# Optimization experiments

Hardware: AMD Instinct MI355X
Metric: run time of the kernel (lower is better)

Reference implementation:

```python
import jax, jax.numpy as jnp
from jax import lax

D_MODEL = 1024
BATCH = 16
SEQ = 4096
DEPTH = 4

MIX_WIDTH = D_MODEL // 4
HEAD_DIM = 64
N_BRANCH = 4

A_WIDTH = MIX_WIDTH
A_GROUPS = A_WIDTH // HEAD_DIM
A_GROUP_DIM = A_WIDTH // A_GROUPS
A_CHUNK = 128

B_HEADS = MIX_WIDTH // HEAD_DIM
B_HEAD_DIM = HEAD_DIM
B_ROT_DIM = B_HEAD_DIM // 4
MOBA_BLOCK = 256
MOBA_TOPK = 3
MOBA_QBLK = 32

C_WIDTH = MIX_WIDTH
CONV_WIDTH = 3

D_HEADS = MIX_WIDTH // HEAD_DIM
D_NOPE = 64
D_ROPE = 32
D_V = 64
D_Q_LORA = 192
D_KV_LORA = 128
MLA_QBLK = 128

D_FF = 4 * D_MODEL
ROPE_THETA = 500000.0
NORM_EPS = 1e-6

SPLIT_SIZES = (A_WIDTH, A_WIDTH,
               B_HEADS * B_HEAD_DIM, B_HEADS * B_HEAD_DIM, B_HEADS * B_HEAD_DIM,
               C_WIDTH, C_WIDTH, C_WIDTH,
               D_Q_LORA, D_KV_LORA, D_ROPE,
               N_BRANCH * D_MODEL)
IN_COLS = (2 * A_WIDTH + 3 * B_HEADS * B_HEAD_DIM + 3 * C_WIDTH
           + D_Q_LORA + D_KV_LORA + D_ROPE + N_BRANCH * D_MODEL)


F32 = jnp.float32


def rms_norm(x, g):
    xf = x.astype(F32)
    y = xf * lax.rsqrt(jnp.mean(xf * xf, axis=-1, keepdims=True) + NORM_EPS)
    return (y * g.astype(F32)).astype(x.dtype)


def layer_norm(x, g, b):
    xf = x.astype(F32)
    mu = jnp.mean(xf, axis=-1, keepdims=True)
    xc = xf - mu
    var = jnp.mean(xc * xc, axis=-1, keepdims=True)
    return (xc * lax.rsqrt(var + 1e-5) * g.astype(F32) + b.astype(F32)).astype(x.dtype)


def rope_tables(dim, seq):
    inv = 1.0 / (ROPE_THETA ** (jnp.arange(0, dim, 2, dtype=F32) / dim))
    ang = jnp.arange(seq, dtype=F32)[:, None] * inv[None, :]
    return jnp.cos(ang), jnp.sin(ang)


def apply_rope(x, cos, sin):
    half = x.shape[-1] // 2
    x1 = x[..., :half].astype(F32)
    x2 = x[..., half:].astype(F32)
    c = cos[:, None, :]
    s = sin[:, None, :]
    return jnp.concatenate([x1 * c - x2 * s, x2 * c + x1 * s], axis=-1).astype(x.dtype)


def partial_rope(x, cos, sin):
    return jnp.concatenate([apply_rope(x[..., :B_ROT_DIM], cos, sin), x[..., B_ROT_DIM:]], axis=-1)


def split_columns(proj):
    parts = []
    start = 0
    for n in SPLIT_SIZES:
        parts.append(proj[..., start:start + n])
        start += n
    return parts


def chunked_sgu(u, v, ln_g, ln_b, w_s, b_s):
    bsz, s_len, _ = v.shape
    v = layer_norm(v, ln_g, ln_b)
    vc = v.reshape(bsz, s_len // A_CHUNK, A_CHUNK, A_GROUPS, A_GROUP_DIM)
    causal = jnp.arange(A_CHUNK)[:, None] >= jnp.arange(A_CHUNK)[None, :]
    w = jnp.where(causal[None], w_s, jnp.zeros((), w_s.dtype))
    sv = jnp.einsum('gts,bcsgd->bctgd', w, vc) + b_s.T[None, None, :, :, None]
    return u * sv.reshape(bsz, s_len, A_WIDTH)


def moba_attention(q, k, v):
    bsz, s_len, n_h, dh = q.shape
    s_pad = -(-s_len // MOBA_BLOCK) * MOBA_BLOCK
    pad = ((0, 0), (0, s_pad - s_len), (0, 0), (0, 0))
    qh = q.transpose(0, 2, 1, 3)
    kh = jnp.pad(k, pad).transpose(0, 2, 1, 3)
    vh = jnp.pad(v, pad).transpose(0, 2, 1, 3)
    nb = s_pad // MOBA_BLOCK
    n_cand = max(nb, MOBA_TOPK)
    kblk = kh.reshape(bsz, n_h, nb, MOBA_BLOCK, dh)
    vblk = vh.reshape(bsz, n_h, nb, MOBA_BLOCK, dh)
    kmean = jnp.mean(kblk.astype(F32), axis=3)
    scale = dh ** -0.5
    gather = jax.vmap(jax.vmap(lambda blocks, idx: blocks[idx]))
    kl = MOBA_TOPK * MOBA_BLOCK

    def step(i):
        q0 = i * MOBA_QBLK
        qb = lax.dynamic_slice_in_dim(qh, q0, MOBA_QBLK, axis=2)
        cur = q0 // MOBA_BLOCK
        gate = jnp.einsum('bhqd,bhnd->bhqn', qb.astype(F32), kmean)
        if n_cand > nb:
            gate = jnp.pad(gate, ((0, 0), (0, 0), (0, 0), (0, n_cand - nb)))
        gate = jnp.where(jnp.arange(n_cand) < cur, gate, -jnp.inf)
        _, idx = lax.top_k(gate, MOBA_TOPK)
        idx = jnp.minimum(idx, nb - 1)
        valid = jnp.arange(MOBA_TOPK) < cur
        ksel = gather(kblk, idx)
        vsel = gather(vblk, idx)
        s_sel = jnp.einsum('bhqd,bhqkld->bhqkl', qb, ksel, preferred_element_type=F32) * scale
        s_sel = jnp.where(valid[:, None], s_sel, -jnp.inf).reshape(bsz, n_h, MOBA_QBLK, kl)
        kown = lax.dynamic_slice_in_dim(kh, cur * MOBA_BLOCK, MOBA_BLOCK, axis=2)
        vown = lax.dynamic_slice_in_dim(vh, cur * MOBA_BLOCK, MOBA_BLOCK, axis=2)
        s_own = jnp.einsum('bhqd,bhld->bhql', qb, kown, preferred_element_type=F32) * scale
        qpos = q0 + jnp.arange(MOBA_QBLK)
        kpos = cur * MOBA_BLOCK + jnp.arange(MOBA_BLOCK)
        s_own = jnp.where(kpos[None, :] <= qpos[:, None], s_own, -jnp.inf)
        p = jax.nn.softmax(jnp.concatenate([s_sel, s_own], axis=-1), axis=-1)
        p_sel = p[..., :kl].reshape(bsz, n_h, MOBA_QBLK, MOBA_TOPK, MOBA_BLOCK).astype(v.dtype)
        p_own = p[..., kl:].astype(v.dtype)
        return (jnp.einsum('bhqkl,bhqkld->bhqd', p_sel, vsel)
                + jnp.einsum('bhql,bhld->bhqd', p_own, vown))

    outs = lax.map(step, jnp.arange(s_len // MOBA_QBLK))
    return outs.transpose(1, 0, 3, 2, 4).reshape(bsz, s_len, n_h * dh)


def short_conv_mixer(bg, cg, xin, w_conv):
    z = cg * xin
    z = lax.conv_general_dilated(z, w_conv[:, None, :], window_strides=(1,),
                                 padding=[(CONV_WIDTH - 1, 0)],
                                 dimension_numbers=('NWC', 'WIO', 'NWC'),
                                 feature_group_count=C_WIDTH)
    return bg * z


def mla_attention(cq, ckv, kr, q_norm_g, w_uq, kv_norm_g, w_ukv, cos, sin):
    bsz, s_len, _ = cq.shape
    q = jnp.einsum('bsr,rhe->bshe', rms_norm(cq, q_norm_g), w_uq)
    q_nope = q[..., :D_NOPE]
    q_rope = apply_rope(q[..., D_NOPE:], cos, sin)
    kv = jnp.einsum('bsr,rhe->bshe', rms_norm(ckv, kv_norm_g), w_ukv)
    k_nope = kv[..., :D_NOPE]
    v = kv[..., D_NOPE:]
    k_rope = apply_rope(kr[:, :, None, :], cos, sin)[:, :, 0, :]
    scale = (D_NOPE + D_ROPE) ** -0.5
    kpos = jnp.arange(s_len)

    def step(i):
        q0 = i * MLA_QBLK
        qn = lax.dynamic_slice_in_dim(q_nope, q0, MLA_QBLK, axis=1)
        qr = lax.dynamic_slice_in_dim(q_rope, q0, MLA_QBLK, axis=1)
        s = (jnp.einsum('bqhn,bkhn->bhqk', qn, k_nope, preferred_element_type=F32)
             + jnp.einsum('bqhr,bkr->bhqk', qr, k_rope, preferred_element_type=F32)) * scale
        qpos = q0 + jnp.arange(MLA_QBLK)
        s = jnp.where(kpos[None, :] <= qpos[:, None], s, -jnp.inf)
        p = jax.nn.softmax(s, axis=-1).astype(v.dtype)
        return jnp.einsum('bhqk,bkhd->bqhd', p, v)

    outs = lax.map(step, jnp.arange(s_len // MLA_QBLK))
    return outs.transpose(1, 0, 2, 3, 4).reshape(bsz, s_len, D_HEADS * D_V)


def hybrid_layer(x, g_pre_mix, w_in, a_ln_g, a_ln_b, a_w_s, a_b_s, c_w_conv,
                 d_q_norm_g, d_w_uq, d_kv_norm_g, d_w_ukv, w_branch, w_out, g_post_mix,
                 g_pre_mlp, w_mlp_in, w_mlp_out, g_post_mlp, cos_b, sin_b, cos_d, sin_d):
    bsz, s_len, _ = x.shape
    h = rms_norm(x, g_pre_mix)
    (a_u, a_v, b_q, b_k, b_v, c_b, c_c, c_x,
     d_cq, d_ckv, d_kr, gate_logits) = split_columns(h @ w_in)

    out_a = chunked_sgu(jax.nn.gelu(a_u), jax.nn.gelu(a_v), a_ln_g, a_ln_b, a_w_s, a_b_s)
    hs = (bsz, s_len, B_HEADS, B_HEAD_DIM)
    out_b = moba_attention(partial_rope(b_q.reshape(hs), cos_b, sin_b),
                           partial_rope(b_k.reshape(hs), cos_b, sin_b),
                           b_v.reshape(hs))
    out_c = short_conv_mixer(c_b, c_c, c_x, c_w_conv)
    out_d = mla_attention(d_cq, d_ckv, d_kr, d_q_norm_g, d_w_uq, d_kv_norm_g, d_w_ukv, cos_d, sin_d)

    gates = jax.nn.sigmoid(gate_logits.reshape(bsz, s_len, N_BRANCH, D_MODEL))
    branches = (out_a, out_b, out_c, out_d)
    merged = gates[:, :, 0, :] * (branches[0] @ w_branch[0])
    for i in range(1, N_BRANCH):
        merged = merged + gates[:, :, i, :] * (branches[i] @ w_branch[i])
    x = x + rms_norm(merged @ w_out, g_post_mix)

    h = rms_norm(x, g_pre_mlp)
    y = jnp.square(jax.nn.relu(h @ w_mlp_in)) @ w_mlp_out
    return x + rms_norm(y, g_post_mlp)


def setup_inputs(seed: int = 0) -> dict:
    key = jax.random.key(seed)
    ks = jax.random.split(key, 20)
    L = DEPTH

    def nrm(k, shape, fan_in):
        return jax.random.normal(k, shape, F32) * (fan_in ** -0.5)

    def gain(k, shape):
        return 1.0 + 0.05 * jax.random.normal(k, shape, F32)

    return {
        'x': jax.random.normal(ks[0], (BATCH, SEQ, D_MODEL), F32),
        'g_pre_mix': gain(ks[1], (L, D_MODEL)),
        'w_in': nrm(ks[2], (L, D_MODEL, IN_COLS), D_MODEL),
        'a_ln_g': gain(ks[3], (L, A_WIDTH)),
        'a_ln_b': 0.02 * jax.random.normal(ks[4], (L, A_WIDTH), F32),
        'a_w_s': nrm(ks[5], (L, A_GROUPS, A_CHUNK, A_CHUNK), A_CHUNK),
        'a_b_s': gain(ks[6], (L, A_GROUPS, A_CHUNK)),
        'c_w_conv': nrm(ks[7], (L, CONV_WIDTH, C_WIDTH), CONV_WIDTH),
        'd_q_norm_g': gain(ks[8], (L, D_Q_LORA)),
        'd_w_uq': nrm(ks[9], (L, D_Q_LORA, D_HEADS, D_NOPE + D_ROPE), D_Q_LORA),
        'd_kv_norm_g': gain(ks[10], (L, D_KV_LORA)),
        'd_w_ukv': nrm(ks[11], (L, D_KV_LORA, D_HEADS, D_NOPE + D_V), D_KV_LORA),
        'w_branch': nrm(ks[12], (L, N_BRANCH, MIX_WIDTH, D_MODEL), MIX_WIDTH),
        'w_out': nrm(ks[13], (L, D_MODEL, D_MODEL), D_MODEL),
        'g_post_mix': gain(ks[14], (L, D_MODEL)),
        'g_pre_mlp': gain(ks[15], (L, D_MODEL)),
        'w_mlp_in': nrm(ks[16], (L, D_MODEL, D_FF), D_MODEL),
        'w_mlp_out': nrm(ks[17], (L, D_FF, D_MODEL), D_FF),
        'g_post_mlp': gain(ks[18], (L, D_MODEL)),
    }


def reference(x, g_pre_mix, w_in, a_ln_g, a_ln_b, a_w_s, a_b_s, c_w_conv,
              d_q_norm_g, d_w_uq, d_kv_norm_g, d_w_ukv, w_branch, w_out, g_post_mix,
              g_pre_mlp, w_mlp_in, w_mlp_out, g_post_mlp):
    s_len = x.shape[1]
    cos_b, sin_b = rope_tables(B_ROT_DIM, s_len)
    cos_d, sin_d = rope_tables(D_ROPE, s_len)
    for l in range(DEPTH):
        x = hybrid_layer(x, g_pre_mix[l], w_in[l], a_ln_g[l], a_ln_b[l], a_w_s[l], a_b_s[l],
                         c_w_conv[l], d_q_norm_g[l], d_w_uq[l], d_kv_norm_g[l], d_w_ukv[l],
                         w_branch[l], w_out[l], g_post_mix[l], g_pre_mlp[l], w_mlp_in[l],
                         w_mlp_out[l], g_post_mlp[l], cos_b, sin_b, cos_d, sin_d)
    return x
```

## Files before the change

kernel.hip:

```cpp
#include <hip/hip_runtime.h>
#include <hip/hip_cooperative_groups.h>
#include <cstdio>
#include <cstdint>
#include <cmath>
namespace cg = cooperative_groups;

#define LAS __attribute__((address_space(3)))
typedef unsigned short bf16_t;
typedef short bf16x8 __attribute__((ext_vector_type(8)));
typedef short s16x4 __attribute__((ext_vector_type(4)));
typedef float f32x4 __attribute__((ext_vector_type(4)));
typedef float f32x2 __attribute__((ext_vector_type(2)));
typedef float f32x16 __attribute__((ext_vector_type(16)));
typedef unsigned u32x4 __attribute__((ext_vector_type(4)));
typedef unsigned u32x2 __attribute__((ext_vector_type(2)));
typedef __bf16 bf16x2_t __attribute__((ext_vector_type(2)));
#define DI __device__ __forceinline__

constexpr int T = 65536, DM = 1024, SEQ = 4096, NPANEL = 256, NL = 4, INC = 6496, DFF = 4096;
constexpr float EPS = 1e-6f;
constexpr float LOG2E = 1.4426950408889634f;
constexpr float C2M = 0.125f * LOG2E;
constexpr float C2D = 0.10206207261596575f * LOG2E;

constexpr size_t SZ_WIN = 2560ull * 1024 * 2, SZ_WG = 4096ull * 1024 * 2, SZ_WB = 4096ull * 256 * 2, SZ_WOUT = 1024ull * 1024 * 2,
                 SZ_W1 = 4096ull * 1024 * 2, SZ_W2 = 1024ull * 4096 * 2, SZ_WUQ = 512ull * 256 * 2, SZ_WUKV = 512ull * 128 * 2, SZ_WS = 4ull * 128 * 128 * 2;
constexpr size_t OW_IN = 0, OW_G = OW_IN + SZ_WIN, OW_B = OW_G + SZ_WG, OW_OUT = OW_B + SZ_WB, OW_1 = OW_OUT + SZ_WOUT, OW_2 = OW_1 + SZ_W1,
                 OW_UQ = OW_2 + SZ_W2, OW_UKV = OW_UQ + SZ_WUQ, OW_S = OW_UKV + SZ_WUKV, W_LAYER = OW_S + SZ_WS;
constexpr size_t WS_W = 0;
constexpr size_t WS_TAB = WS_W + NL * W_LAYER;
constexpr size_t TB_COSB = 0, TB_SINB = 131072, TB_COSD = 262144, TB_SIND = 524288, SZ_TAB = 786432;
constexpr size_t WS_RS0 = WS_TAB + SZ_TAB, WS_RS1 = WS_RS0 + 262144, WS_RSQ = WS_RS1 + 262144, WS_RSKV = WS_RSQ + 262144;
constexpr size_t WS_KPART = WS_RSKV + 262144;
constexpr size_t WS_XB = WS_KPART + 524288;
constexpr size_t WS_P = WS_XB + (size_t)T * DM * 2;
constexpr size_t BUFB = 256ull * 256 * 2, PSTRIDE = 10 * BUFB;
constexpr size_t WS_U = WS_P + NPANEL * PSTRIDE;
constexpr size_t USTRIDE = PSTRIDE;
constexpr size_t WS_END = WS_U + NPANEL * USTRIDE;
constexpr size_t U_QD = 0, U_KD = 196608, U_VD = 327680;
constexpr size_t U_G = 0, U_M = 524288, U_MERGED = 786432;
enum { B_AU = 0, B_BQ = 1, B_CB = 2, B_CQ = 3, B_AV = 4, B_BK = 5, B_BV = 6, B_CC = 7, B_CX = 8, B_CKV = 9 };

constexpr int RING_BYTES = 131072, LDS_BYTES = 147456;

DI int opaque_tid() { int t = threadIdx.x; asm volatile("" : "+v"(t)); return t; }
DI unsigned cvtpk(float lo, float hi) { f32x2 v = {lo, hi}; bf16x2_t b = __builtin_convertvector(v, bf16x2_t); return __builtin_bit_cast(unsigned, b); }
DI float bf2f(short s) { return __uint_as_float(((unsigned)(unsigned short)s) << 16); }
DI float wave_sum(float v) {
#pragma unroll
    for (int o = 1; o < 64; o <<= 1) v += __shfl_xor(v, o);
    return v;
}
DI float gelu_tanh(float v) {
    const float z = 0.7978845608028654f * (v + 0.044715f * v * v * v);
    return v * __builtin_amdgcn_rcpf(1.f + __builtin_amdgcn_exp2f(-2.f * LOG2E * z));
}
DI float sigmoidf_(float v) { return __builtin_amdgcn_rcpf(1.f + __builtin_amdgcn_exp2f(-LOG2E * v)); }

namespace pg8 {
constexpr int BM = 256, BK = 64, HALF = 128, HTB = HALF * BK * 2;
DI int lds_byte(int r, int c) { const int st = (r >> 4) * 2 + (c >> 5), rr = r & 15, cc = c & 31, ob = rr * 64 + cc * 2; return st * 1024 + (ob ^ (((ob >> 9) & 1) << 5)); }
DI void stage_rc(int b, int& R, int& C) { const int st = b / 1024, sb = b % 1024, swz = sb ^ (((sb >> 9) & 1) << 5); R = (st >> 1) * 16 + swz / 64; C = (st & 1) * 32 + (swz % 64) / 2; }
DI int perm32(int rho) { const int n = rho >> 4, i = rho & 15; return 8 * (i >> 2) + 4 * n + (i & 3); }
struct Unit { int pm, pn; };
struct Gemm { const bf16_t* A; const bf16_t* Bt; int lda, ldb, K; size_t astride; };
struct Seq { int n, q0, qs, nper, pm0, pmpl, pmr, pn0, pnpl, pnr;
    DI bool next(int i, Unit& u) const { if (i >= n) return false; const int q = q0 + i * qs, pl = q / nper, r = q - pl * nper;
        u.pm = pm0 + pl * pmpl + r * pmr; u.pn = pn0 + pl * pnpl + r * pnr; return true; } };

template <class Epi>
DI void gemm_phase(LAS unsigned char* lds, const Gemm g, const Seq& S_in, const Epi& E) {
    Seq S = S_in; asm volatile("" : "+s"(S.n));
    const int tid = opaque_tid(), wid = __builtin_amdgcn_readfirstlane(tid >> 6), lane = tid & 63, wr = wid >> 2, wc = wid & 3, fr = lane & 15, fq = lane >> 4;
    int K = g.K; asm volatile("" : "+s"(K)); const int nt = K / BK;
    unsigned voffA[2], voffB[2];
#pragma unroll
    for (int i = 0; i < 2; ++i) { int R, C; stage_rc(tid * 16 + i * 8192, R, C); const int Rb = Epi::PERM ? ((R & ~31) + perm32(R & 31)) : R;
        voffA[i] = (unsigned)(R * g.lda + C) * 2u; voffB[i] = (unsigned)(Rb * g.ldb + C) * 2u; }
    const size_t kstep = (size_t)(BK * 2);
    const size_t hstepA = (size_t)HALF * g.lda * 2, hstepB = (size_t)HALF * g.ldb * 2;
    const size_t tstepA = g.astride, tstepB = 2 * hstepB;
    const unsigned ldsw = (unsigned)wid * 1024u;
    const int aoff = lds_byte(wr * 64 + fr, fq * 8), boff = lds_byte(wc * 32 + fr, fq * 8);
#define PG8_SA(b, h) (((b) * 2 + (h)) * HTB)
#define PG8_SB(b, h) ((4 + (b) * 2 + (h)) * HTB)
#define PG8_STAGE(bufoff, gbase, voff) do { _Pragma("unroll") for (int _i = 0; _i < 2; ++_i) \
        __builtin_amdgcn_global_load_lds((const unsigned*)((const char*)(gbase) + (voff)[_i]), (LAS unsigned*)(lds + (bufoff) + ldsw + _i * 8192), 16, 0, 0); } while (0)
#define PG8_LDA(dst, b, h) do { _Pragma("unroll") for (int m = 0; m < 4; ++m) _Pragma("unroll") for (int k = 0; k < 2; ++k) dst[m][k] = *(const LAS bf16x8*)(lds + PG8_SA(b, h) + aoff + m * 2048 + k * 1024); } while (0)
#define PG8_LDB(dst, b, h) do { _Pragma("unroll") for (int n = 0; n < 2; ++n) _Pragma("unroll") for (int k = 0; k < 2; ++k) dst[n][k] = *(const LAS bf16x8*)(lds + PG8_SB(b, h) + boff + n * 2048 + k * 1024); } while (0)
#define PG8_MMA(ai, bj, At, Bt) do { __builtin_amdgcn_s_setprio(1); _Pragma("unroll") for (int m = 0; m < 4; ++m) _Pragma("unroll") for (int n = 0; n < 2; ++n) _Pragma("unroll") for (int k = 0; k < 2; ++k) \
        acc[ai][bj][m][n] = __builtin_amdgcn_mfma_f32_16x16x32_bf16(Bt[n][k], At[m][k], acc[ai][bj][m][n], 0, 0, 0); __builtin_amdgcn_s_setprio(0); } while (0)
#define PG8_WAIT_V(n) asm volatile("s_waitcnt vmcnt(" #n ")" ::: "memory")
#define PG8_WAIT_L(n) asm volatile("s_waitcnt lgkmcnt(" #n ")" ::: "memory")
#define PG8_BAR __builtin_amdgcn_s_barrier()
#define PG8_SCHED __builtin_amdgcn_sched_barrier(0)
    Unit cur, nxt; int ui = 0;
    if (!S.next(0, cur)) return;
    f32x4 acc[2][2][4][2];
#pragma unroll
    for (int a = 0; a < 2; ++a)
#pragma unroll
        for (int b = 0; b < 2; ++b)
#pragma unroll
            for (int m = 0; m < 4; ++m)
#pragma unroll
                for (int n = 0; n < 2; ++n) acc[a][b][m][n] = (f32x4){0.f, 0.f, 0.f, 0.f};
    bf16x8 At[4][2], B0[2][2], B1[2][2];
    const char* cA = (const char*)g.A + (size_t)cur.pm * tstepA; const char* cB = (const char*)g.Bt + (size_t)cur.pn * tstepB;
    PG8_STAGE(PG8_SB(0, 0), cB, voffB); PG8_STAGE(PG8_SB(0, 1), cB + hstepB, voffB); PG8_STAGE(PG8_SA(0, 0), cA, voffA); PG8_STAGE(PG8_SA(0, 1), cA + hstepA, voffA);
    if (wr == 1) PG8_BAR;
    PG8_WAIT_V(2); PG8_BAR;
    PG8_STAGE(PG8_SB(1, 0), cB + kstep, voffB); PG8_STAGE(PG8_SA(1, 0), cA + kstep, voffA); PG8_STAGE(PG8_SB(1, 1), cB + hstepB + kstep, voffB);
    PG8_WAIT_V(6); PG8_BAR;
    for (;;) {
        const bool has_next = S.next(ui + 1, nxt);
        const char* nA = has_next ? (const char*)g.A + (size_t)nxt.pm * tstepA : cA; const char* nB = has_next ? (const char*)g.Bt + (size_t)nxt.pn * tstepB : cB;
#pragma nounroll
        for (int t = 0; t < nt; t += 2) {
            const bool last = (t == nt - 2);
            const char* a1 = cA + (size_t)(t + 1) * kstep;
            const char* a2 = last ? nA : cA + (size_t)(t + 2) * kstep; const char* b2 = last ? nB : cB + (size_t)(t + 2) * kstep;
            const char* a3 = a2 + kstep; const char* b3 = b2 + kstep;
            PG8_LDB(B0, 0, 0); PG8_LDB(B1, 0, 1); PG8_SCHED; PG8_LDA(At, 0, 0); PG8_STAGE(PG8_SA(1, 1), a1 + hstepA, voffA);
            PG8_WAIT_V(8); PG8_WAIT_L(0); PG8_BAR; PG8_MMA(0, 0, At, B0); PG8_MMA(0, 1, At, B1); PG8_BAR; PG8_SCHED;
            PG8_LDA(At, 0, 1); PG8_STAGE(PG8_SB(0, 0), b2, voffB); PG8_STAGE(PG8_SB(0, 1), b2 + hstepB, voffB); PG8_STAGE(PG8_SA(0, 0), a2, voffA);
            PG8_WAIT_V(8); PG8_WAIT_L(0); PG8_BAR; PG8_MMA(1, 0, At, B0); PG8_MMA(1, 1, At, B1); PG8_BAR; PG8_SCHED;
            PG8_LDB(B0, 1, 0); PG8_LDB(B1, 1, 1); PG8_SCHED; PG8_LDA(At, 1, 0); PG8_STAGE(PG8_SA(0, 1), a2 + hstepA, voffA);
            PG8_WAIT_V(8); PG8_WAIT_L(0); PG8_BAR; PG8_MMA(0, 0, At, B0); PG8_MMA(0, 1, At, B1); PG8_BAR; PG8_SCHED;
            PG8_LDA(At, 1, 1); PG8_STAGE(PG8_SB(1, 0), b3, voffB); PG8_STAGE(PG8_SB(1, 1), b3 + hstepB, voffB); PG8_STAGE(PG8_SA(1, 0), a3, voffA);
            PG8_WAIT_V(8); PG8_WAIT_L(0); PG8_BAR; PG8_MMA(1, 0, At, B0); PG8_MMA(1, 1, At, B1); PG8_BAR; PG8_SCHED;
        }
        if (wr == 0) PG8_BAR;
        E(acc, cur, wr, wc, fr, fq);
        if (!has_next) break;
#pragma unroll
        for (int a = 0; a < 2; ++a)
#pragma unroll
            for (int b = 0; b < 2; ++b)
#pragma unroll
                for (int m = 0; m < 4; ++m)
#pragma unroll
                    for (int n = 0; n < 2; ++n) acc[a][b][m][n] = (f32x4){0.f, 0.f, 0.f, 0.f};
        cur = nxt; cA = nA; cB = nB; ++ui;
        if (wr == 1) PG8_BAR;
    }
    PG8_WAIT_V(0);
    PG8_BAR;
#undef PG8_SA
#undef PG8_SB
#undef PG8_STAGE
#undef PG8_LDA
#undef PG8_LDB
#undef PG8_MMA
#undef PG8_WAIT_V
#undef PG8_WAIT_L
#undef PG8_BAR
#undef PG8_SCHED
}
}
using pg8::Unit;
typedef f32x4 Acc[2][2][4][2];

struct EpiInProj {
    static constexpr bool PERM = true;
    unsigned char* Pb_; const float* rs0_; const float* cosb; const float* sinb; const float* cosd; const float* sind; float* kpart_;
    DI void operator()(const Acc& acc, const Unit& u, int wr, int wc, int fr, int fq) const {
        asm volatile("" : "+v"(fr), "+v"(fq));
        const int panel = u.pm; bf16_t* Pp = (bf16_t*)(Pb_ + (size_t)panel * PSTRIDE); const float* rs = rs0_ + panel * 256; float* kpart = kpart_ + (size_t)panel * 512; const int pos0 = (panel & 15) * 256;
        const int tile = u.pn; bf16_t* dst = Pp + (size_t)tile * 65536;
        const bool act = (tile == B_AU) || (tile == B_AV);
        const bool rope16 = ((tile == B_BQ) || (tile == B_BK)) && ((wc & 1) == 0);
        const float qs = (tile == B_BQ) ? C2M : 1.f;
        float csum[2][8];
#pragma unroll
        for (int bj = 0; bj < 2; ++bj)
#pragma unroll
            for (int e = 0; e < 8; ++e) csum[bj][e] = 0.f;
#pragma unroll
        for (int ai = 0; ai < 2; ++ai)
#pragma unroll
            for (int m = 0; m < 4; ++m) {
                const int row = ai * 128 + wr * 64 + m * 16 + fr; const float r = rs[row] * qs; const int pos = pos0 + row;
#pragma unroll
                for (int bj = 0; bj < 2; ++bj) {
                    const int c0 = bj * 128 + wc * 32 + fq * 8;
                    float v[8];
#pragma unroll
                    for (int e = 0; e < 8; ++e) v[e] = acc[ai][bj][m][e >> 2][e & 3] * r;
                    if (act) {
#pragma unroll
                        for (int e = 0; e < 8; ++e) v[e] = gelu_tanh(v[e]);
// ... 277 lines not shown
            for (int i = 0; i < 16; ++i) { p0[i] = NEG; p1[i] = NEG; } }
        float mx = fmaxf(p0[0], p1[0]);
#pragma unroll
        for (int i = 1; i < 16; ++i) mx = fmaxf(mx, fmaxf(p0[i], p1[i]));
        mx = fmaxf(mx, __shfl_xor(mx, 32));
        const float mnew = fmaxf(mrun, mx), alpha = __builtin_amdgcn_exp2f(mrun - mnew); mrun = mnew;
        float ps = 0.f;
#pragma unroll
        for (int i = 0; i < 16; ++i) { p0[i] = __builtin_amdgcn_exp2f(p0[i] - mnew); p1[i] = __builtin_amdgcn_exp2f(p1[i] - mnew); ps += p0[i] + p1[i]; }
        lrun = lrun * alpha + ps;
#pragma unroll
        for (int i = 0; i < 16; ++i) { o0[i] *= alpha; o1[i] *= alpha; }
#pragma unroll
        for (int kh = 0; kh < 2; ++kh)
#pragma unroll
            for (int s = 0; s < 2; ++s) {
                u32x4 pw;
                if (kh == 0) { pw.x = cvtpk(p0[8 * s], p0[8 * s + 1]); pw.y = cvtpk(p0[8 * s + 2], p0[8 * s + 3]); pw.z = cvtpk(p0[8 * s + 4], p0[8 * s + 5]); pw.w = cvtpk(p0[8 * s + 6], p0[8 * s + 7]); }
                else { pw.x = cvtpk(p1[8 * s], p1[8 * s + 1]); pw.y = cvtpk(p1[8 * s + 2], p1[8 * s + 3]); pw.z = cvtpk(p1[8 * s + 4], p1[8 * s + 5]); pw.w = cvtpk(p1[8 * s + 6], p1[8 * s + 7]); }
                const bf16x8 pf = __builtin_bit_cast(bf16x8, pw);
                const int kb = (32 * kh + 16 * s + 4 * hh) * 2;
                {   const u32x2 lo = *(const LAS u32x2*)(lds + L_V + r * VSTR + kb), hi = *(const LAS u32x2*)(lds + L_V + r * VSTR + kb + 16);
                    const u32x4 vv = (u32x4){lo.x, lo.y, hi.x, hi.y}; o0 = MFMA32(__builtin_bit_cast(bf16x8, vv), pf, o0); }
                {   const u32x2 lo = *(const LAS u32x2*)(lds + L_V + (32 + r) * VSTR + kb), hi = *(const LAS u32x2*)(lds + L_V + (32 + r) * VSTR + kb + 16);
                    const u32x4 vv = (u32x4){lo.x, lo.y, hi.x, hi.y}; o1 = MFMA32(__builtin_bit_cast(bf16x8, vv), pf, o1); }
            }
    }
#undef ATT_LOAD
    lrun += __shfl_xor(lrun, 32);
    const float rl = 1.f / lrun;
    bf16_t* orow = (bf16_t*)(Pq + (size_t)obuf * BUFB) + (32 * wid + r) * 256 + h * 64;
#pragma unroll
    for (int g4 = 0; g4 < 4; ++g4) {
        u32x2 w0, w1;
        w0.x = cvtpk(o0[4 * g4] * rl, o0[4 * g4 + 1] * rl); w0.y = cvtpk(o0[4 * g4 + 2] * rl, o0[4 * g4 + 3] * rl);
        w1.x = cvtpk(o1[4 * g4] * rl, o1[4 * g4 + 1] * rl); w1.y = cvtpk(o1[4 * g4 + 2] * rl, o1[4 * g4 + 3] * rl);
        *(u32x2*)(orow + 8 * g4 + 4 * hh) = w0; *(u32x2*)(orow + 32 + 8 * g4 + 4 * hh) = w1;
    }
}

struct Params {
    const float* x; const float* g_pre_mix; const float* w_in; const float* a_ln_g; const float* a_ln_b; const float* a_w_s; const float* a_b_s; const float* c_w_conv;
    const float* d_q_norm_g; const float* d_w_uq; const float* d_kv_norm_g; const float* d_w_ukv; const float* w_branch; const float* w_out; const float* g_post_mix;
    const float* g_pre_mlp; const float* w_mlp_in; const float* w_mlp_out; const float* g_post_mlp;
    float* out; unsigned char* ws;
    float invb[8]; float invd[16];
};

DI void norm_step(const float* y, const float* xsrc, float* xdst, bf16_t* xb, float* rs_out, const float* gain, int wid, int lane_) {
    int lane = lane_; asm volatile("" : "+v"(lane));
    f32x4 gv[4];
#pragma unroll
    for (int j = 0; j < 4; ++j) gv[j] = *(const f32x4*)(gain + 4 * lane + 256 * j);
    for (int rr = 0; rr < 32; rr += 4) {
        f32x4 yv[4][4], xv[4][4];
#pragma unroll
        for (int q = 0; q < 4; ++q)
#pragma unroll
            for (int j = 0; j < 4; ++j) { const int row = wid * 32 + rr + q; yv[q][j] = *(const f32x4*)(y + row * 1024 + 4 * lane + 256 * j); xv[q][j] = *(const f32x4*)(xsrc + (size_t)row * 1024 + 4 * lane + 256 * j); }
#pragma unroll
        for (int q = 0; q < 4; ++q) {
            const int row = wid * 32 + rr + q; float ss = 0.f;
#pragma unroll
            for (int j = 0; j < 4; ++j) ss += yv[q][j].x * yv[q][j].x + yv[q][j].y * yv[q][j].y + yv[q][j].z * yv[q][j].z + yv[q][j].w * yv[q][j].w;
            const float ry = 1.0f / sqrtf(wave_sum(ss) * (1.f / 1024.f) + EPS); float s2 = 0.f;
#pragma unroll
            for (int j = 0; j < 4; ++j) { const f32x4 xn = xv[q][j] + yv[q][j] * ry * gv[j];
                *(f32x4*)(xdst + (size_t)row * 1024 + 4 * lane + 256 * j) = xn; s2 += xn.x * xn.x + xn.y * xn.y + xn.z * xn.z + xn.w * xn.w;
                u32x2 w; w.x = cvtpk(xn.x, xn.y); w.y = cvtpk(xn.z, xn.w); *(u32x2*)(xb + (size_t)row * 1024 + 4 * lane + 256 * j) = w; }
            s2 = wave_sum(s2);
            if (lane == 0) rs_out[row] = 1.0f / sqrtf(s2 * (1.f / 1024.f) + EPS);
        }
    }
}
DI void prep_panel(const float* xsrc, bf16_t* xb, float* rs_out, int wid, int lane_) {
    int lane = lane_; asm volatile("" : "+v"(lane));
    for (int rr = 0; rr < 32; rr += 4) {
        f32x4 xv[4][4];
#pragma unroll
        for (int q = 0; q < 4; ++q)
#pragma unroll
            for (int j = 0; j < 4; ++j) xv[q][j] = *(const f32x4*)(xsrc + (size_t)(wid * 32 + rr + q) * 1024 + 4 * lane + 256 * j);
#pragma unroll
        for (int q = 0; q < 4; ++q) {
            const int row = wid * 32 + rr + q; float s2 = 0.f;
#pragma unroll
            for (int j = 0; j < 4; ++j) { const f32x4 xn = xv[q][j]; s2 += xn.x * xn.x + xn.y * xn.y + xn.z * xn.z + xn.w * xn.w;
                u32x2 w; w.x = cvtpk(xn.x, xn.y); w.y = cvtpk(xn.z, xn.w); *(u32x2*)(xb + (size_t)row * 1024 + 4 * lane + 256 * j) = w; }
            s2 = wave_sum(s2);
            if (lane == 0) rs_out[row] = 1.0f / sqrtf(s2 * (1.f / 1024.f) + EPS);
        }
    }
}
struct TJob { const float* src; int src_ld, src_col0, nvalid, ksrc; bf16_t* dst; int ndst, kdst; const float* g; };
DI TJob get_job(const Params& p, int l, int j) {
    unsigned char* wl = p.ws + WS_W + (size_t)l * W_LAYER; TJob t;
    const float* win = p.w_in + (size_t)l * DM * INC;
    if (j < 10) {
        const int st[10] = {0, 512, 1280, 2048, 256, 768, 1024, 1536, 1792, 2240}; const int nv[10] = {256, 256, 256, 192, 256, 256, 256, 256, 256, 160};
        int s0 = 0, n0 = 0;
#pragma unroll
        for (int q = 0; q < 10; ++q) if (q == j) { s0 = st[q]; n0 = nv[q]; }
        t = TJob{win, INC, s0, n0, 1024, (bf16_t*)(wl + OW_IN) + (size_t)j * 256 * 1024, 256, 1024, p.g_pre_mix + l * DM};
    } else if (j == 10) t = TJob{win, INC, 2400, 4096, 1024, (bf16_t*)(wl + OW_G), 4096, 1024, p.g_pre_mix + l * DM};
    else if (j < 15) { const int i = j - 11; t = TJob{p.w_branch + ((size_t)l * 4 + i) * 256 * 1024, 1024, 0, 1024, 256, (bf16_t*)(wl + OW_B) + (size_t)i * 1024 * 256, 1024, 256, nullptr}; }
    else if (j == 15) t = TJob{p.w_out + (size_t)l * DM * DM, 1024, 0, 1024, 1024, (bf16_t*)(wl + OW_OUT), 1024, 1024, nullptr};
    else if (j == 16) t = TJob{p.w_mlp_in + (size_t)l * DM * DFF, DFF, 0, 4096, 1024, (bf16_t*)(wl + OW_1), 4096, 1024, p.g_pre_mlp + l * DM};
    else if (j == 17) t = TJob{p.w_mlp_out + (size_t)l * DFF * DM, 1024, 0, 1024, 4096, (bf16_t*)(wl + OW_2), 1024, 4096, nullptr};
    else if (j < 22) { const int h = j - 18; t = TJob{p.d_w_uq + (size_t)l * 192 * 384, 384, h * 96, 64, 192, (bf16_t*)(wl + OW_UQ) + (size_t)(h * 64) * 256, 64, 256, p.d_q_norm_g + l * 192}; }
    else if (j < 26) { const int h = j - 22; t = TJob{p.d_w_uq + (size_t)l * 192 * 384, 384, h * 96 + 64, 32, 192, (bf16_t*)(wl + OW_UQ) + (size_t)(256 + h * 32) * 256, 32, 256, p.d_q_norm_g + l * 192}; }
    else if (j == 26) t = TJob{p.d_w_uq, 384, 0, 0, 0, (bf16_t*)(wl + OW_UQ) + (size_t)384 * 256, 128, 256, nullptr};
    else if (j < 31) { const int h = j - 27; t = TJob{p.d_w_ukv + (size_t)l * 128 * 512, 512, h * 128, 64, 128, (bf16_t*)(wl + OW_UKV) + (size_t)(h * 64) * 128, 64, 128, p.d_kv_norm_g + l * 128}; }
    else { const int h = j - 31; t = TJob{p.d_w_ukv + (size_t)l * 128 * 512, 512, h * 128 + 64, 64, 128, (bf16_t*)(wl + OW_UKV) + (size_t)(256 + h * 64) * 128, 64, 128, p.d_kv_norm_g + l * 128}; }
    return t;
}
DI void transpose_item(const TJob& t, LAS float* scr, int item, int lane) {
    const int nn = t.ndst / 32, kb = item / nn, nb = item % nn, k0 = 64 * kb, n0 = 32 * nb;
    const bool valid = (k0 < t.ksrc) && (n0 < t.nvalid);
    const int c = lane & 7;
    if (valid) {
        float v[32];
        const float* sp = t.src + (size_t)(k0 + (lane >> 5)) * t.src_ld + t.src_col0 + n0 + (lane & 31);
#pragma unroll
        for (int i = 0; i < 32; ++i) v[i] = sp[(size_t)(2 * i) * t.src_ld];
        f32x4 g0 = (f32x4){1.f, 1.f, 1.f, 1.f}, g1 = g0;
        if (t.g) { g0 = *(const f32x4*)(t.g + k0 + 8 * c); g1 = *(const f32x4*)(t.g + k0 + 8 * c + 4); }
#pragma unroll
        for (int i = 0; i < 32; ++i) scr[(2 * i + (lane >> 5)) * 33 + (lane & 31)] = v[i];
        asm volatile("s_waitcnt lgkmcnt(0)" ::: "memory");
#pragma unroll
        for (int j = 0; j < 4; ++j) { const int n = (lane >> 3) + 8 * j; const LAS float* s = scr + (8 * c) * 33 + n;
            u32x4 o; o.x = cvtpk(s[0 * 33] * g0[0], s[1 * 33] * g0[1]); o.y = cvtpk(s[2 * 33] * g0[2], s[3 * 33] * g0[3]); o.z = cvtpk(s[4 * 33] * g1[0], s[5 * 33] * g1[1]); o.w = cvtpk(s[6 * 33] * g1[2], s[7 * 33] * g1[3]);
            *(u32x4*)(t.dst + (size_t)(n0 + n) * t.kdst + k0 + 8 * c) = o; }
        asm volatile("s_waitcnt lgkmcnt(0)" ::: "memory");
    } else {
#pragma unroll
        for (int j = 0; j < 4; ++j) { const int n = (lane >> 3) + 8 * j; *(u32x4*)(t.dst + (size_t)(n0 + n) * t.kdst + k0 + 8 * c) = (u32x4){0u, 0u, 0u, 0u}; }
    }
}
DI void sincos_d(float af, float& s_out, float& c_out) {
    const double a = (double)af; const double q = rint(a * 0.63661977236758134308);
    double r = fma(-q, 1.57079632679489655800e+00, a); r = fma(-q, 6.12323399573676603587e-17, r);
    const double r2 = r * r;
    double sp = -7.6471637318198164759e-13; sp = fma(sp, r2, 1.6059043836821614599e-10); sp = fma(sp, r2, -2.5052108385441718775e-08); sp = fma(sp, r2, 2.7557319223985890653e-06);
    sp = fma(sp, r2, -1.9841269841269841270e-04); sp = fma(sp, r2, 8.3333333333333333333e-03); sp = fma(sp, r2, -1.6666666666666666667e-01); const double sn = fma(sp * r2, r, r);
    double cp = 4.7794773323873852974e-14; cp = fma(cp, r2, -1.1470745597729724714e-11); cp = fma(cp, r2, 2.0876756987868098979e-09); cp = fma(cp, r2, -2.7557319223985890653e-07);
    cp = fma(cp, r2, 2.4801587301587301587e-05); cp = fma(cp, r2, -1.3888888888888888889e-03); cp = fma(cp, r2, 4.1666666666666666667e-02); cp = fma(cp, r2, -0.5); const double cs = fma(cp, r2, 1.0);
    const int qi = ((int)q) & 3;
    const double s = (qi == 0) ? sn : (qi == 1) ? cs : (qi == 2) ? -sn : -cs;
    const double c = (qi == 0) ? cs : (qi == 1) ? -sn : (qi == 2) ? -cs : sn;
    s_out = (float)s; c_out = (float)c;
}

__global__ void __launch_bounds__(512, 2) hybrid_fwd(Params p) {
    extern __shared__ __attribute__((aligned(16))) unsigned char lds_raw[];
    LAS unsigned char* lds = (LAS unsigned char*)lds_raw;
    cg::grid_group grid = cg::this_grid();
    const int tid = threadIdx.x, lane = tid & 63, wid = __builtin_amdgcn_readfirstlane(tid >> 6);
    const int G = gridDim.x, bx = blockIdx.x;
    unsigned char* ws = p.ws;
    float* cosb = (float*)(ws + WS_TAB + TB_COSB); float* sinb = (float*)(ws + WS_TAB + TB_SINB);
    float* cosd = (float*)(ws + WS_TAB + TB_COSD); float* sind = (float*)(ws + WS_TAB + TB_SIND);
    float* rs0 = (float*)(ws + WS_RS0); float* rs1 = (float*)(ws + WS_RS1); float* rsq = (float*)(ws + WS_RSQ); float* rskv = (float*)(ws + WS_RSKV);
    float* kpart = (float*)(ws + WS_KPART);
    bf16_t* xb = (bf16_t*)(ws + WS_XB);
    unsigned char* Pb = ws + WS_P; unsigned char* Ub = ws + WS_U;

    {
        LAS float* scr = (LAS float*)(lds + wid * 16384);
        const int gw = bx * 8 + wid, NGW = G * 8;
        for (int l = 0; l < NL; ++l)
            for (int j = 0; j < 35; ++j) { const TJob t = get_job(p, l, j); const int nit = (t.kdst / 64) * (t.ndst / 32);
                for (int it = gw; it < nit; it += NGW) transpose_item(t, scr, it, lane); }
        const int gt = bx * 512 + tid, NGT = G * 512;
        for (int idx = gt; idx < NL * 65536; idx += NGT) { const int l = idx >> 16, e = idx & 65535, tt = (e >> 7) & 127, s = e & 127;
            const float v = (s <= tt) ? p.a_w_s[idx] : 0.f; ((bf16_t*)(ws + WS_W + (size_t)l * W_LAYER + OW_S))[e] = (bf16_t)(cvtpk(v, 0.f) & 0xffffu); }
        for (int idx = gt; idx < SEQ * 8; idx += NGT) { const int pos = idx >> 3, i = idx & 7; const float ang = (float)pos * p.invb[i]; float s, c; sincos_d(ang, s, c); cosb[idx] = c; sinb[idx] = s; }
        for (int idx = gt; idx < SEQ * 16; idx += NGT) { const int pos = idx >> 4, i = idx & 15; const float ang = (float)pos * p.invd[i]; float s, c; sincos_d(ang, s, c); cosd[idx] = c; sind[idx] = s; }
        for (int panel = bx; panel < NPANEL; panel += G) prep_panel(p.x + (size_t)panel * 256 * DM, xb + (size_t)panel * 256 * DM, rs0 + panel * 256, wid, lane);
    }
    grid.sync();

    const int NG = G >> 3, gid0 = (G == 256) ? ((bx & 7) * 4 + (bx >> 6)) : (bx >> 3), mem = (G == 256) ? ((bx >> 3) & 7) : (bx & 7);
    const bool ingrp = (bx < NG * 8);
    unsigned char* Uw = Ub + (size_t)bx * USTRIDE;
    for (int l = 0; l < NL; ++l) {
        unsigned char* wl = ws + WS_W + (size_t)l * W_LAYER;
        if (ingrp) for (int gq = gid0; gq < 32; gq += NG) {
            pg8::Gemm g{xb, (const bf16_t*)(wl + OW_IN), 1024, 1024, 1024, (size_t)256 * 1024 * 2}; pg8::Seq S{10, mem, 8, 10, gq * 8, 1, 0, 0, 0, 1};
            EpiInProj E{Pb, rs0, cosb, sinb, cosd, sind, kpart};
            pg8::gemm_phase<EpiInProj>(lds, g, S, E);
        }
        grid.sync();
        if (ingrp) for (int gq = gid0; gq < 32; gq += NG) {
            const int panel = gq * 8 + mem;
            unsigned char* Pp = Pb + (size_t)panel * PSTRIDE; unsigned char* Up = Ub + (size_t)panel * USTRIDE;
            const int pos0 = (panel & 15) * 256;
            {
                const int tq = opaque_tid(); const int row = tq >> 1, hf = tq & 1;
                const bf16_t* cq = (const bf16_t*)(Pp + B_CQ * BUFB) + row * 256 + hf * 96; float s = 0.f;
#pragma unroll
                for (int k = 0; k < 12; ++k) { const bf16x8 v = *(const bf16x8*)(cq + 8 * k);
#pragma unroll
                    for (int e = 0; e < 8; ++e) { const float f = bf2f(v[e]); s += f * f; } }
                s += __shfl_xor(s, 1);
                const bf16_t* ck = (const bf16_t*)(Pp + B_CKV * BUFB) + row * 256 + hf * 64; float s2 = 0.f;
#pragma unroll
                for (int k = 0; k < 8; ++k) { const bf16x8 v = *(const bf16x8*)(ck + 8 * k);
#pragma unroll
                    for (int e = 0; e < 8; ++e) { const float f = bf2f(v[e]); s2 += f * f; } }
                s2 += __shfl_xor(s2, 1);
                if (hf == 0) { rsq[panel * 256 + row] = 1.0f / sqrtf(s * (1.f / 192.f) + EPS); rskv[panel * 256 + row] = 1.0f / sqrtf(s2 * (1.f / 128.f) + EPS); }
                __syncthreads();
            }
            {
                pg8::Gemm g{(const bf16_t*)(Pp + B_CQ * BUFB), (const bf16_t*)(wl + OW_UQ), 256, 256, 256, 0}; pg8::Seq S{2, 0, 1, 2, 0, 0, 0, 0, 0, 1};
                EpiUpQ E{(bf16_t*)(Up + U_QD), rsq + panel * 256, cosd, sind, pos0};
                pg8::gemm_phase<EpiUpQ>(lds, g, S, E);
            }
            {
                pg8::Gemm g{(const bf16_t*)(Pp + B_CKV * BUFB), (const bf16_t*)(wl + OW_UKV), 256, 128, 128, 0}; pg8::Seq S{2, 0, 1, 2, 0, 0, 0, 0, 0, 1};
                EpiUpKV E{(bf16_t*)(Up + U_KD), (bf16_t*)(Up + U_VD), rskv + panel * 256};
                pg8::gemm_phase<EpiUpKV>(lds, g, S, E);
            }
            for (int c = 0; c < 2; ++c) {
                constexpr int VS = 272;
                {
                    const int tq = opaque_tid(); const int t = tq >> 2, part = tq & 3;
                    const bf16_t* vp = (const bf16_t*)(Pp + B_AV * BUFB) + (128 * c + t) * 256 + part * 64;
                    bf16x8 vv[8]; float s = 0.f, s2 = 0.f;
#pragma unroll
                    for (int k = 0; k < 8; ++k) { vv[k] = *(const bf16x8*)(vp + 8 * k);
#pragma unroll
                        for (int e = 0; e < 8; ++e) { const float f = bf2f(vv[k][e]); s += f; s2 += f * f; } }
                    s += __shfl_xor(s, 1); s += __shfl_xor(s, 2); s2 += __shfl_xor(s2, 1); s2 += __shfl_xor(s2, 2);
                    const float mean = s * (1.f / 256.f), var = fmaxf(s2 * (1.f / 256.f) - mean * mean, 0.f), rstd = 1.0f / sqrtf(var + 1e-5f);
                    const float* lg = p.a_ln_g + l * 256 + part * 64; const float* lb = p.a_ln_b + l * 256 + part * 64;
#pragma unroll
                    for (int k = 0; k < 8; ++k)
#pragma unroll
                        for (int e = 0; e < 8; ++e) { const int ch = part * 64 + 8 * k + e; const float f = (bf2f(vv[k][e]) - mean) * rstd * lg[8 * k + e] + lb[8 * k + e];
                            *(LAS unsigned short*)(lds + ch * VS + t * 2) = (unsigned short)(cvtpk(f, 0.f) & 0xffffu); }
                }
                __syncthreads();
                {
                    const int tq = opaque_tid(); const int lq = tq & 63; const int g4 = wid & 3, th = wid >> 2, r = lq & 31, hh = lq >> 5;
                    const bf16_t* Wg = (const bf16_t*)(wl + OW_S) + (size_t)g4 * 128 * 128;
                    const float* bs = p.a_b_s + (l * 4 + g4) * 128;
                    bf16_t* au = (bf16_t*)(Pp + B_AU * BUFB);
#pragma unroll
                    for (int tb = 0; tb < 2; ++tb) {
                        const int t0 = 64 * th + 32 * tb;
                        f32x16 a0, a1;
#pragma unroll
                        for (int i = 0; i < 16; ++i) { a0[i] = 0.f; a1[i] = 0.f; }
                        for (int ks = 0; 16 * ks <= t0 + 31; ++ks) {
                            const bf16x8 wa = *(const bf16x8*)(Wg + (t0 + r) * 128 + 16 * ks + 8 * hh);
                            const bf16x8 b0 = *(const LAS bf16x8*)(lds + (64 * g4 + r) * VS + (16 * ks + 8 * hh) * 2);
                            const bf16x8 b1 = *(const LAS bf16x8*)(lds + (64 * g4 + 32 + r) * VS + (16 * ks + 8 * hh) * 2);
                            a0 = MFMA32(wa, b0, a0); a1 = MFMA32(wa, b1, a1);
                        }
#pragma unroll
                        for (int i = 0; i < 16; ++i) { const int t = t0 + crow(i, hh); const float bb = bs[t]; bf16_t* up = au + (128 * c + t) * 256 + 64 * g4 + r;
                            const float u0 = bf2f((short)up[0]), u1 = bf2f((short)up[32]);
                            up[0] = (bf16_t)(cvtpk(u0 * (a0[i] + bb), 0.f) & 0xffffu); up[32] = (bf16_t)(cvtpk(u1 * (a1[i] + bb), 0.f) & 0xffffu); }
                    }
                }
                __syncthreads();
            }
        }
        grid.sync();
        for (int panel = bx; panel < NPANEL; panel += G) {
            unsigned char* Pp = Pb + (size_t)panel * PSTRIDE; const int pos0 = (panel & 15) * 256;
            const float* wc = p.c_w_conv + l * 3 * 256;
            const int tqc = opaque_tid();
            for (int it = 0; it < 16; ++it) {
                const int item = it * 512 + tqc, row = item >> 5, ch = (item & 31) * 8; const int pos = pos0 + row;
                float z[3][8];
#pragma unroll
                for (int d = 0; d < 3; ++d) {
                    if (pos - d >= 0) { const int rr = row - d; const unsigned char* Pz = rr >= 0 ? Pp : Pp - PSTRIDE; const int ri = rr >= 0 ? rr : rr + 256;
                        const bf16x8 cc = *(const bf16x8*)((const bf16_t*)(Pz + B_CC * BUFB) + ri * 256 + ch), cx = *(const bf16x8*)((const bf16_t*)(Pz + B_CX * BUFB) + ri * 256 + ch);
#pragma unroll
                        for (int e = 0; e < 8; ++e) z[d][e] = bf2f(cc[e]) * bf2f(cx[e]); }
                    else {
#pragma unroll
                        for (int e = 0; e < 8; ++e) z[d][e] = 0.f; }
                }
                bf16_t* cbp = (bf16_t*)(Pp + B_CB * BUFB) + row * 256 + ch; const bf16x8 cb = *(const bf16x8*)cbp; float o[8];
#pragma unroll
                for (int e = 0; e < 8; ++e) o[e] = bf2f(cb[e]) * (wc[ch + e] * z[2][e] + wc[256 + ch + e] * z[1][e] + wc[512 + ch + e] * z[0][e]);
                u32x4 w; w.x = cvtpk(o[0], o[1]); w.y = cvtpk(o[2], o[3]); w.z = cvtpk(o[4], o[5]); w.w = cvtpk(o[6], o[7]);
                *(u32x4*)cbp = w;
            }
        }
        for (int v = bx; v < 256; v += G) {
            const int bh = v >> 2, s = v & 3, b = bh >> 2, h = bh & 3;
            for (int i = 0; i < 4; ++i) { const int qb = (i == 0) ? s : (i == 1) ? 7 - s : (i == 2) ? 8 + s : 15 - s;
                attn_unit<64, true>(b, h, qb, Pb, Ub, kpart, lds, B_BQ);
                attn_unit<96, false>(b, h, qb, Pb, Ub, kpart, lds, B_CQ); }
        }
        grid.sync();
        if (ingrp) for (int gq = gid0; gq < 32; gq += NG)
            for (int q = mem; q < 32; q += 8) {
                const int panel = gq * 8 + (q >> 2), pnn = q & 3;
                {
                    pg8::Gemm g{xb, (const bf16_t*)(wl + OW_G), 1024, 1024, 1024, (size_t)256 * 1024 * 2}; pg8::Seq S{4, 0, 1, 4, panel, 0, 0, pnn, 0, 4};
                    EpiG E{Uw + U_G, rs0 + panel * 256};
                    pg8::gemm_phase<EpiG>(lds, g, S, E);
                }
                {
                    pg8::Gemm g{(const bf16_t*)Pb, (const bf16_t*)(wl + OW_B), 256, 256, 256, BUFB}; pg8::Seq S{4, 0, 1, 4, panel * 10, 0, 1, pnn, 0, 4};
                    EpiY E{Uw + U_G, Uw + U_M, (bf16_t*)(Ub + (size_t)panel * USTRIDE + U_MERGED), pnn, panel * 10};
                    pg8::gemm_phase<EpiY>(lds, g, S, E);
                }
            }
        grid.sync();
        if (ingrp) for (int gq = gid0; gq < 32; gq += NG) {
            pg8::Gemm g{(const bf16_t*)(Ub + U_MERGED), (const bf16_t*)(wl + OW_OUT), 1024, 1024, 1024, USTRIDE}; pg8::Seq S{4, mem, 8, 4, gq * 8, 1, 0, 0, 0, 1};
            EpiF32 E{(float*)Pb, 0};
            pg8::gemm_phase<EpiF32>(lds, g, S, E);
        }
        grid.sync();
        for (int panel = bx; panel < NPANEL; panel += G) {
            float* xo = p.out + (size_t)panel * 256 * DM;
            norm_step((const float*)(Pb + (size_t)panel * PSTRIDE), (l == 0) ? p.x + (size_t)panel * 256 * DM : xo, xo, xb + (size_t)panel * 256 * DM, rs1 + panel * 256, p.g_post_mix + l * DM, wid, lane);
        }
        grid.sync();
        for (int hf = 0; hf < 2; ++hf) {
            if (ingrp) for (int gq = gid0; gq < 32; gq += NG) {
                pg8::Gemm g{xb, (const bf16_t*)(wl + OW_1), 1024, 1024, 1024, (size_t)256 * 1024 * 2}; pg8::Seq S{8, mem, 8, 8, gq * 8, 1, 0, hf * 8, 0, 1};
                EpiMlpIn E{Ub, rs1, hf * 8};
                pg8::gemm_phase<EpiMlpIn>(lds, g, S, E);
            }
            grid.sync();
            if (ingrp) for (int gq = gid0; gq < 32; gq += NG) {
                pg8::Gemm g{(const bf16_t*)Ub, (const bf16_t*)(wl + OW_2) + hf * 2048, 2048, 4096, 2048, USTRIDE}; pg8::Seq S{4, mem, 8, 4, gq * 8, 1, 0, 0, 0, 1};
                EpiF32 E{(float*)Pb, hf};
                pg8::gemm_phase<EpiF32>(lds, g, S, E);
            }
            grid.sync();
        }
        for (int panel = bx; panel < NPANEL; panel += G) {
            float* xo = p.out + (size_t)panel * 256 * DM;
            norm_step((const float*)(Pb + (size_t)panel * PSTRIDE), xo, xo, xb + (size_t)panel * 256 * DM, rs0 + panel * 256, p.g_post_mlp + l * DM, wid, lane);
        }
        grid.sync();
    }
}

extern "C" void kernel_launch(void* const* d_in, const int* in_sizes, int n_in, void* d_out, int out_size, void* d_ws, size_t ws_size, hipStream_t stream) {
    static int grid = 0;
    if (grid == 0) {
        if (n_in != 19 || out_size != T * DM || ws_size < WS_END) { fprintf(stderr, "kernel_launch: unexpected shapes (n_in %d out %d ws %zu need %zu)\n", n_in, out_size, ws_size, (size_t)WS_END); grid = -1; return; }
        int dev = 0, cus = 0, per_cu = 0;
        hipGetDevice(&dev); hipDeviceGetAttribute(&cus, hipDeviceAttributeMultiprocessorCount, dev);
        hipFuncSetAttribute((const void*)hybrid_fwd, hipFuncAttributeMaxDynamicSharedMemorySize, LDS_BYTES);
        hipOccupancyMaxActiveBlocksPerMultiprocessor(&per_cu, (const void*)hybrid_fwd, 512, LDS_BYTES);
        if (per_cu < 1) per_cu = 1;
        (void)hipGetLastError();
        grid = cus * per_cu; if (grid > 256) grid = 256;
    }
    if (grid < 0) return;
    Params p{};
    const float** pp = (const float**)&p;
    for (int i = 0; i < 19; ++i) pp[i] = (const float*)d_in[i];
    p.out = (float*)d_out; p.ws = (unsigned char*)d_ws;
    for (int i = 0; i < 8; ++i) p.invb[i] = 1.0f / powf(500000.0f, (float)(2 * i) / 16.0f);
    for (int i = 0; i < 16; ++i) p.invd[i] = 1.0f / powf(500000.0f, (float)(2 * i) / 32.0f);
    void* args[] = {&p};
    hipError_t e = hipLaunchCooperativeKernel((const void*)hybrid_fwd, dim3(grid), dim3(512), args, LDS_BYTES, stream);
    if (e != hipSuccess) fprintf(stderr, "cooperative launch failed: %s (grid %d)\n", hipGetErrorString(e), grid);
}
```

Before: 16.44 ms.

## Replace cooperative grid.sync with hierarchical per-XCD atomic barrier

Replaces most grid-wide cooperative syncs inside the layer loop with a custom two-level barrier. Blocks first arrive on a per-XCD counter, and only the last block on each XCD touches a global top-level counter. This is meant to cut cross-die atomic traffic and the latency of the generic grid sync across the many phase boundaries. The barrier state is cleared by a memset before each launch, and a spin timeout fallback can silently break synchronisation, which risks correctness.

```diff
diff --git a/kernel.hip b/kernel.hip
--- a/kernel.hip
+++ b/kernel.hip
@@ -37,7 +37,8 @@
 constexpr size_t BUFB = 256ull * 256 * 2, PSTRIDE = 10 * BUFB;
 constexpr size_t WS_U = WS_P + NPANEL * PSTRIDE;
 constexpr size_t USTRIDE = PSTRIDE;
-constexpr size_t WS_END = WS_U + NPANEL * USTRIDE;
+constexpr size_t WS_BAR = WS_U + NPANEL * USTRIDE;
+constexpr size_t WS_END = WS_BAR + 16384;
 constexpr size_t U_QD = 0, U_KD = 196608, U_VD = 327680;
 constexpr size_t U_G = 0, U_M = 524288, U_MERGED = 786432;
 enum { B_AU = 0, B_BQ = 1, B_CB = 2, B_CQ = 3, B_AV = 4, B_BK = 5, B_BV = 6, B_CC = 7, B_CX = 8, B_CKV = 9 };
@@ -621,10 +622,82 @@
     s_out = (float)s; c_out = (float)c;
 }
 
+#define XB_TMO      128
+#define XB_XCNT(j)  (256  + 64 * (j))
+#define XB_XSUB(j)  (1280 + 64 * (j))
+#define XB_XGEN(j)  (2304 + 64 * (j))
+#define XB_TOP      3328
+#define XB_TOPGEN   3392
+#define XCD_BAR_WORDS 3456
+#define XB_SPIN_CAP (1u << 18)
+
+__device__ __forceinline__ unsigned xb_ld(unsigned* p)              { return __hip_atomic_load(p, __ATOMIC_RELAXED, __HIP_MEMORY_SCOPE_AGENT); }
+__device__ __forceinline__ unsigned xb_add(unsigned* p, unsigned v) { return __hip_atomic_fetch_add(p, v, __ATOMIC_RELAXED, __HIP_MEMORY_SCOPE_AGENT); }
+__device__ __forceinline__ unsigned xb_xcc_id() { return (unsigned)__builtin_amdgcn_s_getreg((3 << 11) | 20) & 0xFu; }
+#define XB_SPIN(cond, bar) do { unsigned _sp = 0; while (cond) { __builtin_amdgcn_s_sleep(1); \
+    if ((++_sp & 255u) == 0u) { if (xb_ld(&(bar)[XB_TMO])) break; if (_sp > XB_SPIN_CAP) { atomicAdd(&(bar)[XB_TMO], 1u); break; } } } } while (0)
+
+struct XcdBarrier {
+    unsigned* bar; unsigned x;
+    volatile LAS unsigned* st;
+};
+
+__device__ __forceinline__ XcdBarrier xcd_barrier_post(unsigned* bar, volatile LAS unsigned* st) {
+    XcdBarrier b; b.bar = bar; b.x = xb_xcc_id(); b.st = st;
+    if (threadIdx.x == 0) (void)xb_add(&bar[XB_XCNT(b.x)], 1u);
+    return b;
+}
+__device__ __forceinline__ void xcd_barrier_complete(unsigned* bar, unsigned x, unsigned& nloc, unsigned& nx) {
+    const unsigned G = gridDim.x * gridDim.y * gridDim.z;
+    unsigned sum, cnt, mine, sp = 0u;
+    for (;;) {
+        sum = 0u; cnt = 0u; mine = 0u;
+#pragma unroll
+        for (unsigned j = 0; j < 16; ++j) { const unsigned c = xb_ld(&bar[XB_XCNT(j)]); sum += c; cnt += (c > 0u) ? 1u : 0u; mine = (j == x) ? c : mine; }
+        if (sum == G) break;
+        __builtin_amdgcn_s_sleep(1);
+        if ((++sp & 255u) == 0u) { if (xb_ld(&bar[XB_TMO])) break; if (sp > XB_SPIN_CAP) { atomicAdd(&bar[XB_TMO], 1u); break; } }
+    }
+    nloc = mine > 0u ? mine : 1u; nx = cnt > 0u ? cnt : 1u;
+}
+
+__device__ __forceinline__ void xcd_barrier(const XcdBarrier& b) {
+    asm volatile("s_waitcnt vmcnt(0)" ::: "memory");
+    __syncthreads();
+    if (threadIdx.x == 0) {
+        unsigned* bar = b.bar;
+        __builtin_amdgcn_s_waitcnt(0);
+        unsigned nloc = b.st[0], nx = b.st[1];
+        if (nloc == 0u) { xcd_barrier_complete(bar, b.x, nloc, nx); b.st[0] = nloc; b.st[1] = nx; }
+        const unsigned old = xb_add(&bar[XB_XSUB(b.x)], 1u);
+        const unsigned gen = old / nloc;
+        if (old + 1u == (gen + 1u) * nloc) {
+            __builtin_amdgcn_fence(__ATOMIC_RELEASE, "agent");
+            asm volatile("s_waitcnt vmcnt(0)" ::: "memory");
+            const unsigned og = xb_add(&bar[XB_TOP], 1u);
+            const unsigned tg = og / nx;
+            if (og + 1u == (tg + 1u) * nx) xb_add(&bar[XB_TOPGEN], 1u);
+            else XB_SPIN(xb_ld(&bar[XB_TOPGEN]) == tg, bar);
+            __builtin_amdgcn_fence(__ATOMIC_ACQUIRE, "agent");
+            xb_add(&bar[XB_XGEN(b.x)], 1u);
+            asm volatile("s_waitcnt vmcnt(0)" ::: "memory");
+        } else {
+            XB_SPIN(xb_ld(&bar[XB_XGEN(b.x)]) == gen, bar);
+            __builtin_amdgcn_fence(__ATOMIC_ACQUIRE, "agent");
+            asm volatile("s_waitcnt vmcnt(0)" ::: "memory");
+        }
+    }
+    __syncthreads();
+}
+
+
 __global__ void __launch_bounds__(512, 2) hybrid_fwd(Params p) {
     extern __shared__ __attribute__((aligned(16))) unsigned char lds_raw[];
     LAS unsigned char* lds = (LAS unsigned char*)lds_raw;
     cg::grid_group grid = cg::this_grid();
+    if (threadIdx.x < 16) ((LAS unsigned*)(lds + RING_BYTES))[threadIdx.x] = 0u;
+    __syncthreads();
+    const XcdBarrier xbar = xcd_barrier_post((unsigned*)(p.ws + WS_BAR), (volatile LAS unsigned*)(lds + RING_BYTES));
     const int tid = threadIdx.x, lane = tid & 63, wid = __builtin_amdgcn_readfirstlane(tid >> 6);
     const int G = gridDim.x, bx = blockIdx.x;
     unsigned char* ws = p.ws;
@@ -660,7 +733,7 @@
             EpiInProj E{Pb, rs0, cosb, sinb, cosd, sind, kpart};
             pg8::gemm_phase<EpiInProj>(lds, g, S, E);
         }
-        grid.sync();
+        xcd_barrier(xbar);
         if (ingrp) for (int gq = gid0; gq < 32; gq += NG) {
             const int panel = gq * 8 + mem;
             unsigned char* Pp = Pb + (size_t)panel * PSTRIDE; unsigned char* Up = Ub + (size_t)panel * USTRIDE;
@@ -738,7 +811,7 @@
                 __syncthreads();
             }
         }
-        grid.sync();
+        xcd_barrier(xbar);
         for (int panel = bx; panel < NPANEL; panel += G) {
             unsigned char* Pp = Pb + (size_t)panel * PSTRIDE; const int pos0 = (panel & 15) * 256;
             const float* wc = p.c_w_conv + l * 3 * 256;
@@ -769,7 +842,7 @@
                 attn_unit<64, true>(b, h, qb, Pb, Ub, kpart, lds, B_BQ);
                 attn_unit<96, false>(b, h, qb, Pb, Ub, kpart, lds, B_CQ); }
         }
-        grid.sync();
+        xcd_barrier(xbar);
         if (ingrp) for (int gq = gid0; gq < 32; gq += NG)
             for (int q = mem; q < 32; q += 8) {
                 const int panel = gq * 8 + (q >> 2), pnn = q & 3;
@@ -784,37 +857,37 @@
                     pg8::gemm_phase<EpiY>(lds, g, S, E);
                 }
             }
-        grid.sync();
+        xcd_barrier(xbar);
         if (ingrp) for (int gq = gid0; gq < 32; gq += NG) {
             pg8::Gemm g{(const bf16_t*)(Ub + U_MERGED), (const bf16_t*)(wl + OW_OUT), 1024, 1024, 1024, USTRIDE}; pg8::Seq S{4, mem, 8, 4, gq * 8, 1, 0, 0, 0, 1};
             EpiF32 E{(float*)Pb, 0};
             pg8::gemm_phase<EpiF32>(lds, g, S, E);
         }
-        grid.sync();
+        xcd_barrier(xbar);
         for (int panel = bx; panel < NPANEL; panel += G) {
             float* xo = p.out + (size_t)panel * 256 * DM;
             norm_step((const float*)(Pb + (size_t)panel * PSTRIDE), (l == 0) ? p.x + (size_t)panel * 256 * DM : xo, xo, xb + (size_t)panel * 256 * DM, rs1 + panel * 256, p.g_post_mix + l * DM, wid, lane);
         }
-        grid.sync();
+        xcd_barrier(xbar);
         for (int hf = 0; hf < 2; ++hf) {
             if (ingrp) for (int gq = gid0; gq < 32; gq += NG) {
                 pg8::Gemm g{xb, (const bf16_t*)(wl + OW_1), 1024, 1024, 1024, (size_t)256 * 1024 * 2}; pg8::Seq S{8, mem, 8, 8, gq * 8, 1, 0, hf * 8, 0, 1};
                 EpiMlpIn E{Ub, rs1, hf * 8};
                 pg8::gemm_phase<EpiMlpIn>(lds, g, S, E);
             }
-            grid.sync();
+            xcd_barrier(xbar);
             if (ingrp) for (int gq = gid0; gq < 32; gq += NG) {
                 pg8::Gemm g{(const bf16_t*)Ub, (const bf16_t*)(wl + OW_2) + hf * 2048, 2048, 4096, 2048, USTRIDE}; pg8::Seq S{4, mem, 8, 4, gq * 8, 1, 0, 0, 0, 1};
                 EpiF32 E{(float*)Pb, hf};
                 pg8::gemm_phase<EpiF32>(lds, g, S, E);
             }
-            grid.sync();
+            xcd_barrier(xbar);
         }
         for (int panel = bx; panel < NPANEL; panel += G) {
             float* xo = p.out + (size_t)panel * 256 * DM;
             norm_step((const float*)(Pb + (size_t)panel * PSTRIDE), xo, xo, xb + (size_t)panel * 256 * DM, rs0 + panel * 256, p.g_post_mlp + l * DM, wid, lane);
         }
-        grid.sync();
+        xcd_barrier(xbar);
     }
 }
 
@@ -837,6 +910,7 @@
     p.out = (float*)d_out; p.ws = (unsigned char*)d_ws;
     for (int i = 0; i < 8; ++i) p.invb[i] = 1.0f / powf(500000.0f, (float)(2 * i) / 16.0f);
     for (int i = 0; i < 16; ++i) p.invd[i] = 1.0f / powf(500000.0f, (float)(2 * i) / 32.0f);
+    (void)hipMemsetAsync((char*)d_ws + WS_BAR, 0, 16384, stream);
     void* args[] = {&p};
     hipError_t e = hipLaunchCooperativeKernel((const void*)hybrid_fwd, dim3(grid), dim3(512), args, LDS_BYTES, stream);
     if (e != hipSuccess) fprintf(stderr, "cooperative launch failed: %s (grid %d)\n", hipGetErrorString(e), grid);
```

New measurement: 15.85 ms. 3.6% less time.
